# Optimization experiments

Hardware: AMD Instinct MI355X
Metric: run time of the kernel (lower is better)

Reference implementation:

```python
import math
import jax, jax.numpy as jnp
from jax import lax
import numpy as np


D_MODEL = 1024
BATCH = 16
SEQ = 2048
DEPTH = 1

D_MIX = D_MODEL
HEAD_DIM = 64
N_ATTN_HEADS = 8
N_KV_GROUPS = 2
HEADS_PER_GROUP = N_ATTN_HEADS // N_KV_GROUPS
D_ATTN = N_ATTN_HEADS * HEAD_DIM
D_KV = N_KV_GROUPS * HEAD_DIM
N_BRANCH = 3
D_CONV = D_MIX - D_ATTN
CONV_WIDTH = 3
CMP_BLOCK = 32
CMP_STRIDE = 16
CMP_HIDDEN = 256
SEL_BLOCK = 64
SEL_TOPK = 16
N_LOCAL_FORCED = 2
WINDOW = 512
Q_CHUNK = 32
N_BUCKETS = 32
MAX_DISTANCE = 128
D_FF = -(-(8 * D_MODEL // 3) // 256) * 256
D_IN_PROJ = D_ATTN + 6 * D_KV + N_BRANCH * N_ATTN_HEADS + 3 * D_CONV
EPS = 1e-6
NEG_INF = -1e30
FORCED_SCORE = 1e6


def rms_norm(x, gain):
    x32 = x.astype(jnp.float32)
    y = x32 * lax.rsqrt(jnp.mean(x32 * x32, axis=-1, keepdims=True) + EPS)
    return y.astype(x.dtype) * gain


def t5_bucket(rel):
    n = jnp.maximum(rel, 0)
    max_exact = N_BUCKETS // 2
    nf = jnp.maximum(n, 1).astype(jnp.float32)
    large = max_exact + (jnp.log(nf / max_exact) / math.log(MAX_DISTANCE / max_exact)
                         * (N_BUCKETS - max_exact)).astype(jnp.int32)
    return jnp.where(n < max_exact, n, jnp.minimum(large, N_BUCKETS - 1))


def head_bias(table, rel):
    b = table[t5_bucket(rel)]
    return jnp.moveaxis(b, -1, 0).reshape((N_KV_GROUPS, HEADS_PER_GROUP) + tuple(rel.shape))


def masked_softmax(logits, mask):
    logits = jnp.where(mask, logits.astype(jnp.float32), NEG_INF)
    p = jax.nn.softmax(logits, axis=-1)
    return p * jnp.any(mask, axis=-1, keepdims=True)


def nsa_mixer(q, k_c, v_c, k_s, v_s, k_w, v_w, gate_logits, q_gain, k_cmp_gain, k_sel_gain,
              k_win_gain, cmp_pos_k, cmp_pos_v, w_ck1, w_ck2, w_cv1, w_cv2, rel_bias_table):
    bsz, seq = q.shape[0], q.shape[1]
    G, HPG, DH = N_KV_GROUPS, HEADS_PER_GROUP, HEAD_DIM
    scale = DH ** -0.5
    t_pos = np.arange(seq)

    q = rms_norm(q.reshape(bsz, seq, G, HPG, DH), q_gain).transpose(0, 2, 3, 1, 4)

    def kv_heads(a):
        return a.reshape(bsz, seq, G, DH).transpose(0, 2, 1, 3)

    n_cmp = (seq - CMP_BLOCK) // CMP_STRIDE + 1
    cmp_start = np.arange(n_cmp) * CMP_STRIDE
    cmp_end = cmp_start + CMP_BLOCK - 1
    cmp_idx = cmp_start[:, None] + np.arange(CMP_BLOCK)[None, :]

    def compress(a, pos_emb, w1, w2):
        blocks = kv_heads(a)[:, :, cmp_idx] + pos_emb
        flat = blocks.reshape(bsz, G, n_cmp, CMP_BLOCK * DH)
        return jnp.dot(jax.nn.silu(jnp.dot(flat, w1)), w2)

    kc = rms_norm(compress(k_c, cmp_pos_k, w_ck1, w_ck2), k_cmp_gain)
    vc = compress(v_c, cmp_pos_v, w_cv1, w_cv2)
    rel_c = t_pos[:, None] - cmp_end[None, :]
    logits_c = jnp.einsum('bghsd,bgnd->bghsn', q, kc) * scale + head_bias(rel_bias_table, rel_c)
    p_c = masked_softmax(logits_c, jnp.asarray(rel_c >= 0))
    o_c = jnp.einsum('bghsn,bgnd->bghsd', p_c.astype(vc.dtype), vc)

    n_sel = seq // SEL_BLOCK
    top_k = min(SEL_TOPK, n_sel)
    sel_start = np.arange(n_sel) * SEL_BLOCK
    overlap = np.clip(np.minimum(cmp_end[:, None], sel_start[None, :] + SEL_BLOCK - 1)
                      - np.maximum(cmp_start[:, None], sel_start[None, :]) + 1, 0, None) / CMP_STRIDE
    p_slc = jnp.einsum('bghsn,nj->bgsj', p_c, jnp.asarray(overlap, jnp.float32))
    dist_blk = (t_pos // SEL_BLOCK)[:, None] - np.arange(n_sel)[None, :]
    valid = dist_blk >= 0
    forced = (np.arange(n_sel)[None, :] == 0) | (valid & (dist_blk < N_LOCAL_FORCED))
    score = jnp.where(valid, jnp.where(forced, FORCED_SCORE, p_slc), NEG_INF)
    sel_idx = lax.top_k(score, top_k)[1]

    k_blocks = rms_norm(kv_heads(k_s), k_sel_gain).reshape(bsz, G, n_sel, SEL_BLOCK, DH)
    v_blocks = kv_heads(v_s).reshape(bsz, G, n_sel, SEL_BLOCK, DH)
    tab_g = rel_bias_table.reshape(N_BUCKETS, G, HPG)
    b_ar = jnp.arange(bsz)[:, None, None, None]
    g_ar = jnp.arange(G)[None, :, None, None]
    n_tok = top_k * SEL_BLOCK

    pad = ((0, 0), (0, 0), (WINDOW, 0), (0, 0))
    kwin = jnp.pad(rms_norm(kv_heads(k_w), k_win_gain), pad)
    vwin = jnp.pad(kv_heads(v_w), pad)
    span = WINDOW + Q_CHUNK
    rel_w = WINDOW + np.arange(Q_CHUNK)[:, None] - np.arange(span)[None, :]
    bias_w = head_bias(rel_bias_table, rel_w)

    def chunk(ci):
        s0 = ci * Q_CHUNK
        t_q = s0 + jnp.arange(Q_CHUNK)
        qc = lax.dynamic_slice_in_dim(q, s0, Q_CHUNK, axis=3)
        idx = lax.dynamic_slice_in_dim(sel_idx, s0, Q_CHUNK, axis=2)
        kg = k_blocks[b_ar, g_ar, idx].reshape(bsz, G, Q_CHUNK, n_tok, DH)
        vg = v_blocks[b_ar, g_ar, idx].reshape(bsz, G, Q_CHUNK, n_tok, DH)
        key_pos = (idx[..., None] * SEL_BLOCK + jnp.arange(SEL_BLOCK)).reshape(bsz, G, Q_CHUNK, n_tok)
        rel_s = t_q[None, None, :, None] - key_pos
        bias_s = jnp.moveaxis(tab_g[t5_bucket(rel_s), g_ar], -1, 2)
        logits_s = jnp.einsum('bghqd,bgqkd->bghqk', qc, kg) * scale + bias_s
        p_s = masked_softmax(logits_s, (rel_s >= 0)[:, :, None])
        o_s = jnp.einsum('bghqk,bgqkd->bghqd', p_s.astype(vg.dtype), vg)
        kw = lax.dynamic_slice_in_dim(kwin, s0, span, axis=2)
        vw = lax.dynamic_slice_in_dim(vwin, s0, span, axis=2)
        key_pos_w = s0 - WINDOW + jnp.arange(span)
        rel = t_q[:, None] - key_pos_w[None, :]
        mask_w = (rel >= 0) & (rel < WINDOW) & (key_pos_w[None, :] >= 0)
        logits_w = jnp.einsum('bghqd,bgkd->bghqk', qc, kw) * scale + bias_w
        p_w = masked_softmax(logits_w, mask_w)
        o_w = jnp.einsum('bghqk,bgkd->bghqd', p_w.astype(vw.dtype), vw)
        return o_s, o_w

    o_s, o_w = lax.map(chunk, jnp.arange(seq // Q_CHUNK))

    def unchunk(o):
        return jnp.moveaxis(o, 0, 3).reshape(bsz, G, HPG, seq, DH)

    gates = jax.nn.sigmoid(gate_logits.reshape(bsz, seq, G, HPG, N_BRANCH)).transpose(0, 2, 3, 1, 4)
    o = gates[..., 0:1] * o_c + gates[..., 1:2] * unchunk(o_s) + gates[..., 2:3] * unchunk(o_w)
    return o.transpose(0, 3, 1, 2, 4).reshape(bsz, seq, D_ATTN)


def short_conv_mixer(b_gate, c_gate, xt, conv_w):
    seq = xt.shape[1]
    u = c_gate * xt
    u_pad = jnp.pad(u, ((0, 0), (CONV_WIDTH - 1, 0), (0, 0)))
    conv = sum(u_pad[:, k:k + seq] * conv_w[k] for k in range(CONV_WIDTH))
    return b_gate * conv


def swiglu(h, w1, w3, w2):
    return jnp.dot(jax.nn.silu(jnp.dot(h, w1)) * jnp.dot(h, w3), w2)


def setup_inputs(seed: int = 0) -> dict:
    key = jax.random.key(seed)
    ks = jax.random.split(key, 25)
    L = DEPTH

    def nrm(k, shape, s):
        return jax.random.normal(k, shape, jnp.float32) * s

    def gain(k, shape):
        return 1.0 + nrm(k, shape, 0.02)

    return {
        "x": nrm(ks[0], (BATCH, SEQ, D_MODEL), 1.0),
        "c": nrm(ks[1], (BATCH, D_MODEL), 1.0),
        "w_ada": nrm(ks[2], (L, D_MODEL, 6 * D_MODEL), 0.5 * D_MODEL ** -0.5),
        "b_ada": nrm(ks[3], (L, 6 * D_MODEL), 0.02),
        "norm1_gain": gain(ks[4], (L, D_MODEL)),
        "w_in": nrm(ks[5], (L, D_MODEL, D_IN_PROJ), D_MODEL ** -0.5),
        "q_gain": gain(ks[6], (L, HEAD_DIM)),
        "k_cmp_gain": gain(ks[7], (L, HEAD_DIM)),
        "k_sel_gain": gain(ks[8], (L, HEAD_DIM)),
        "k_win_gain": gain(ks[9], (L, HEAD_DIM)),
        "cmp_pos_k": nrm(ks[10], (L, CMP_BLOCK, HEAD_DIM), 0.1),
        "cmp_pos_v": nrm(ks[11], (L, CMP_BLOCK, HEAD_DIM), 0.1),
        "w_ck1": nrm(ks[12], (L, CMP_BLOCK * HEAD_DIM, CMP_HIDDEN), (CMP_BLOCK * HEAD_DIM) ** -0.5),
        "w_ck2": nrm(ks[13], (L, CMP_HIDDEN, HEAD_DIM), CMP_HIDDEN ** -0.5),
        "w_cv1": nrm(ks[14], (L, CMP_BLOCK * HEAD_DIM, CMP_HIDDEN), (CMP_BLOCK * HEAD_DIM) ** -0.5),
        "w_cv2": nrm(ks[15], (L, CMP_HIDDEN, HEAD_DIM), CMP_HIDDEN ** -0.5),
        "rel_bias_table": nrm(ks[16], (N_BUCKETS, N_ATTN_HEADS), 0.5),
        "conv_w": nrm(ks[17], (L, CONV_WIDTH, D_CONV), CONV_WIDTH ** -0.5),
        "attn_out_gain": gain(ks[18], (L, D_ATTN)),
        "conv_out_gain": gain(ks[19], (L, D_CONV)),
        "w_out": nrm(ks[20], (L, D_MIX, D_MODEL), D_MIX ** -0.5),
        "norm2_gain": gain(ks[21], (L, D_MODEL)),
        "w_ff1": nrm(ks[22], (L, D_MODEL, D_FF), D_MODEL ** -0.5),
        "w_ff3": nrm(ks[23], (L, D_MODEL, D_FF), D_MODEL ** -0.5),
        "w_ff2": nrm(ks[24], (L, D_FF, D_MODEL), D_FF ** -0.5),
    }


def reference(x, c, w_ada, b_ada, norm1_gain, w_in, q_gain, k_cmp_gain, k_sel_gain, k_win_gain,
              cmp_pos_k, cmp_pos_v, w_ck1, w_ck2, w_cv1, w_cv2, rel_bias_table, conv_w,
              attn_out_gain, conv_out_gain, w_out, norm2_gain, w_ff1, w_ff3, w_ff2):
    split_points = np.cumsum([D_ATTN] + [D_KV] * 6 + [N_BRANCH * N_ATTN_HEADS] + [D_CONV] * 3)[:-1].tolist()
    for layer in range(DEPTH):
        mod = jnp.dot(jax.nn.silu(c), w_ada[layer]) + b_ada[layer]
        shift1, scale1, gate1, shift2, scale2, gate2 = jnp.split(mod[:, None, :], 6, axis=-1)

        h = rms_norm(x, norm1_gain[layer]) * (1 + scale1) + shift1
        proj = jnp.dot(h, w_in[layer])
        q, k_c, v_c, k_s, v_s, k_w, v_w, gate_logits, b_gate, c_gate, xt = jnp.split(proj, split_points, axis=-1)
        y_attn = nsa_mixer(q, k_c, v_c, k_s, v_s, k_w, v_w, gate_logits, q_gain[layer],
                           k_cmp_gain[layer], k_sel_gain[layer], k_win_gain[layer],
                           cmp_pos_k[layer], cmp_pos_v[layer], w_ck1[layer], w_ck2[layer],
                           w_cv1[layer], w_cv2[layer], rel_bias_table)
        y_conv = short_conv_mixer(b_gate, c_gate, xt, conv_w[layer])
        y = jnp.concatenate([rms_norm(y_attn, attn_out_gain[layer]),
                             rms_norm(y_conv, conv_out_gain[layer])], axis=-1)
        x = x + gate1 * jnp.dot(y, w_out[layer])

        h2 = rms_norm(x, norm2_gain[layer]) * (1 + scale2) + shift2
        x = x + gate2 * swiglu(h2, w_ff1[layer], w_ff3[layer], w_ff2[layer])
    return x
```

## Files before the change

### kernel.hip

```cpp
#include <hip/hip_runtime.h>
#include <cstdio>
#include <cstdint>

constexpr int DM = 1024, NB = 16, SEQ = 2048, MTOK = NB * SEQ, HD = 64, NH = 8;
constexpr int NPROJ = 2840, DFF = 2816, NCMP = 127;
constexpr float EPSF = 1e-6f;

typedef _Float16 h16;
typedef _Float16 h16x4 __attribute__((ext_vector_type(4)));
typedef _Float16 h16x8 __attribute__((ext_vector_type(8)));
typedef __bf16 bf16x8_t __attribute__((ext_vector_type(8)));

constexpr size_t MiB = 1u << 20;
constexpr size_t WS_CTL = 0;
constexpr size_t WS_MOD = 1 * MiB;
constexpr size_t WS_BIAS13 = 1 * MiB + 512 * 1024;
constexpr size_t WS_SSQ2 = 2 * MiB;
constexpr size_t WS_KCNH = 4 * MiB;
constexpr size_t WS_KCNL = 4 * MiB + 512 * 1024;
constexpr size_t WS_VCC = 5 * MiB;
constexpr size_t WS_GATES = 6 * MiB;
constexpr size_t WS_A1H = 40 * MiB, WS_A1L = 104 * MiB;
constexpr size_t WS_QH = 168 * MiB, WS_QL = 200 * MiB;
constexpr size_t WS_KCH = 232 * MiB, WS_KCL = 240 * MiB, WS_VC = 248 * MiB, WS_KS = 256 * MiB, WS_VS = 264 * MiB, WS_KW = 272 * MiB, WS_VW = 280 * MiB;
// ... 354 lines not shown
                    }
                    *(h16x8*)(X1 + (size_t)row * 1024 + col) = xh;
                    *(h16x8*)(A2 + (size_t)row * 1024 + col) = ah;
                }
            }
        }
#pragma unroll
        for (int ai = 0; ai < 2; ++ai)
#pragma unroll
            for (int m = 0; m < 4; ++m) {
                float s = ss[ai][m];
                s += __shfl_xor(s, 16); s += __shfl_xor(s, 32);
                if (fq == 0) SSQ[(size_t)(u.pm * 256 + 128 * ai + 64 * wr + 16 * m + fr) * 16 + u.pn * 4 + wc] = s;
            }
    }
};
DEVI void ph_outproj_fast(const Params& P, unsigned char* lds_raw) {
    fg::Gemm g{(const h16*)(P.ws + WS_Y), nullptr, (const h16*)(P.ws + WS_WOUT), MTOK, 1024, 1024, 1024, (size_t)128 * 1024 * 2, 1024};
    fg::StaticOrder S; S.init(MTOK, 1024, gridDim.x, blockIdx.x);
    EF_outproj E{&P};
    fg::gemm_phase<EF_outproj>((FG_LAS unsigned char*)lds_raw, g, S, E);
}

struct EF_inproj {
    static constexpr bool PERM = true;
    const Params* P;
    DEVI void operator()(const fg::f32x4 (&acc)[2][2][4][2], const fg::Unit& u, int wr, int wc, int fr, int fq) const {
        const Params& p = *P;
        const int pn = u.pn;
        if (pn < 5) {
            const int gi = 4 * pn + wc;
            const int kind = gi < 8 ? 0 : 1 + ((gi - 8) >> 1), g = gi & 1;
            const bool normed = (kind == 0 || kind == 3 || kind == 5);
            const float qsc = kind == 0 ? 0.125f * 1.4426950408889634f : 1.f;
            const float* gn = kind == 0 ? p.q_gain : kind == 3 ? p.k_sel_gain : p.k_win_gain;
            fg::f32x4 gv[2][2];
#pragma unroll
            for (int bj = 0; bj < 2; ++bj)
#pragma unroll
                for (int n = 0; n < 2; ++n) gv[bj][n] = normed ? *(const fg::f32x4*)(gn + 32 * bj + 8 * fq + 4 * n) : (fg::f32x4){1.f, 1.f, 1.f, 1.f};
            h16* base = (h16*)(p.ws + (kind == 0 ? WS_QH : kind == 1 ? WS_KCH : kind == 2 ? WS_VC : kind == 3 ? WS_KS : kind == 4 ? WS_VS : kind == 5 ? WS_KW : WS_VW));
#pragma unroll
            for (int ai = 0; ai < 2; ++ai)
#pragma unroll
                for (int m = 0; m < 4; ++m) {
                    const int row = u.pm * 256 + 128 * ai + 64 * wr + 16 * m + fr;
                    float ss = 0.f;
#pragma unroll
                    for (int bj = 0; bj < 2; ++bj)
#pragma unroll
                        for (int n = 0; n < 2; ++n) { const fg::f32x4 v = acc[ai][bj][m][n]; ss += (v[0] * v[0] + v[1] * v[1]) + (v[2] * v[2] + v[3] * v[3]); }
                    ss += __shfl_xor(ss, 16); ss += __shfl_xor(ss, 32);
                    const float rstd = normed ? rsqrtf(ss * (1.f / 64.f) + EPSF) : 1.f;
                    h16* dst = kind == 0 ? base + (size_t)row * 512 + gi * 64 : base + ((size_t)((row >> 11) * 2 + g) * 2048 + (row & 2047)) * 64;
#pragma unroll
                    for (int bj = 0; bj < 2; ++bj) {
                        h16x8 o;
                        if (kind == 4 || kind == 6) {
                            bf16x8_t ob;
#pragma unroll
                            for (int n = 0; n < 2; ++n)
#pragma unroll
                                for (int i = 0; i < 4; ++i) ob[4 * n + i] = (__bf16)acc[ai][bj][m][n][i];
                            o = __builtin_bit_cast(h16x8, ob);
                        } else {
#pragma unroll
                            for (int n = 0; n < 2; ++n)
#pragma unroll
                                for (int i = 0; i < 4; ++i) o[4 * n + i] = (h16)(acc[ai][bj][m][n][i] * (rstd * qsc) * gv[bj][n][i]);
                        }
                        *(h16x8*)(dst + 32 * bj + 8 * fq) = o;
                    }
                }
        } else if (pn < 11) {
            h16* BCX = (h16*)(p.ws + WS_BCX);
#pragma unroll
            for (int ai = 0; ai < 2; ++ai)
#pragma unroll
                for (int m = 0; m < 4; ++m) {
                    const int row = u.pm * 256 + 128 * ai + 64 * wr + 16 * m + fr;
#pragma unroll
                    for (int bj = 0; bj < 2; ++bj) {
                        h16x8 o;
#pragma unroll
                        for (int n = 0; n < 2; ++n)
#pragma unroll
                            for (int i = 0; i < 4; ++i) o[4 * n + i] = (h16)acc[ai][bj][m][n][i];
                        *(h16x8*)(BCX + (size_t)row * 1536 + 256 * (pn - 5) + 128 * bj + 32 * wc + 8 * fq) = o;
                    }
                }
        } else {
            if (wc == 0 && fq < 3) {
                float* GA = (float*)(p.ws + WS_GATES);
#pragma unroll
                for (int ai = 0; ai < 2; ++ai)
#pragma unroll
                    for (int m = 0; m < 4; ++m) {
                        const int row = u.pm * 256 + 128 * ai + 64 * wr + 16 * m + fr;
#pragma unroll
                        for (int n = 0; n < 2; ++n) *(fg::f32x4*)(GA + (size_t)row * 24 + 8 * fq + 4 * n) = acc[ai][0][m][n];
                    }
            }
        }
    }
};
DEVI void ph_inproj_fast(const Params& P, unsigned char* lds_raw) {
    fg::Gemm g{(const h16*)(P.ws + WS_A1H), nullptr, (const h16*)(P.ws + WS_WIN), MTOK, 3072, 1024, 1024, (size_t)128 * 1024 * 2, 1024};
    fg::StaticOrder S; S.init(MTOK, 3072, gridDim.x, blockIdx.x);
    EF_inproj E{&P};
    fg::gemm_phase<EF_inproj>((FG_LAS unsigned char*)lds_raw, g, S, E);
}

constexpr size_t WS_SH2H = 140 * MiB;
constexpr size_t WS_HIDP = 104 * MiB;
struct EF_compress {
    static constexpr bool PERM = false;
    const Params* P;
    DEVI void operator()(const fg::f32x4 (&acc)[2][2][4][2], const fg::Unit& u, int wr, int wc, int fr, int fq) const {
        const Params& p = *P;
        float* HID = (float*)(p.ws + WS_HIDP) + (size_t)(u.pn >> 1) * 4096 * 512 + 256 * (u.pn & 1);
#pragma unroll
        for (int bj = 0; bj < 2; ++bj)
#pragma unroll
            for (int n = 0; n < 2; ++n) {
                const int col = 128 * bj + 32 * wc + 16 * n + 4 * fq;
#pragma unroll
                for (int ai = 0; ai < 2; ++ai)
#pragma unroll
                    for (int m = 0; m < 4; ++m) {
                        const int row = u.pm * 256 + 128 * ai + 64 * wr + 16 * m + fr;
                        *(fg::f32x4*)(HID + (size_t)row * 512 + col) = acc[ai][bj][m][n];
                    }
            }
    }
};
DEVI void ph_compress_fast(const Params& P, unsigned char* lds_raw) {
    fg::Gemm g{(const h16*)(P.ws + WS_KCH), (const h16*)(P.ws + WS_VC), (const h16*)(P.ws + WS_WC1), 4096, 2048, 512, 1024, (size_t)2048 * 64 * 2, 2048};
    fg::StaticOrder S; S.init(4096, 2048, gridDim.x, blockIdx.x);
    EF_compress E{&P};
    fg::gemm_phase<EF_compress>((FG_LAS unsigned char*)lds_raw, g, S, E);
}
struct EF_bias13 {
    static constexpr bool PERM = true;
    const Params* P;
    DEVI void operator()(const fg::f32x4 (&acc)[2][2][4][2], const fg::Unit& u, int wr, int wc, int fr, int fq) const {
        if (wr != 0) return;
        float* bias13 = (float*)(P->ws + WS_BIAS13) + fr * 5632 + 128 * u.pn + 32 * wc + 8 * fq;
#pragma unroll
        for (int n = 0; n < 2; ++n) { *(fg::f32x4*)(bias13 + 4 * n) = acc[0][0][0][n]; *(fg::f32x4*)(bias13 + 2816 + 4 * n) = acc[0][1][0][n]; }
    }
};
DEVI void ph_bias13_gemm(const Params& P, unsigned char* lds_raw) {
    fg::Gemm g{(const h16*)(P.ws + WS_SH2H), nullptr, (const h16*)(P.ws + WS_W13), 256, 5632, 1024, 1024, (size_t)128 * 1024 * 2, 1024};
    const bool wide = gridDim.x >= 150;
    const int G = wide ? 22 : (int)gridDim.x, c = wide ? (int)blockIdx.x - 128 : (int)blockIdx.x;
    if (c < 0 || c >= G) return;
    fg::StaticOrder S; S.init(256, 5632, G, c);
    EF_bias13 E{&P};
    fg::gemm_phase<EF_bias13>((FG_LAS unsigned char*)lds_raw, g, S, E);
}
constexpr size_t WS_MODP = 37 * MiB;
constexpr size_t WS_POSBP = 9 * MiB + 64 * 1024;
DEVI void fma16(float (&acc)[16], const float* s, float w) {
    const float4 s0 = *(const float4*)(s), s1 = *(const float4*)(s + 4), s2 = *(const float4*)(s + 8), s3 = *(const float4*)(s + 12);
    acc[0] += s0.x * w; acc[1] += s0.y * w; acc[2] += s0.z * w; acc[3] += s0.w * w; acc[4] += s1.x * w; acc[5] += s1.y * w; acc[6] += s1.z * w; acc[7] += s1.w * w;
    acc[8] += s2.x * w; acc[9] += s2.y * w; acc[10] += s2.z * w; acc[11] += s2.w * w; acc[12] += s3.x * w; acc[13] += s3.y * w; acc[14] += s3.z * w; acc[15] += s3.w * w;
}
DEVI void ph_prep2(const Params& P, float* lds) {
    const int tid = threadIdx.x, blk = blockIdx.x;
    if (blk < 96) {
        const int ks = blk & 7, jc = blk >> 3;
        float* sT = lds;
        for (int i = tid; i < 2048; i += 512) { const int kk = i >> 4, b = i & 15; sT[i] = siluf(P.c[b * 1024 + ks * 128 + kk]); }
        __syncthreads();
        const int j = jc * 512 + tid;
        float acc[16];
#pragma unroll
        for (int b = 0; b < 16; ++b) acc[b] = 0.f;
        const float* w = P.w_ada + (size_t)(ks * 128) * 6144 + j;
#pragma unroll 1
        for (int k0 = 0; k0 < 128; k0 += 16) {
            float wv32[16];
#pragma unroll
            for (int kk = 0; kk < 16; ++kk) wv32[kk] = w[(size_t)(k0 + kk) * 6144];
#pragma unroll
            for (int kk = 0; kk < 16; ++kk) { fma16(acc, sT + (k0 + kk) * 16, wv32[kk]); if ((kk & 3) == 3) __builtin_amdgcn_sched_barrier(0); }
        }
        float* modp = (float*)(P.ws + WS_MODP);
#pragma unroll
        for (int b = 0; b < 16; ++b) modp[(size_t)(ks * 16 + b) * 6144 + j] = acc[b];
        __syncthreads();
    } else if (blk < 112) {
        const int ks = blk - 96, which = tid >> 8, j = tid & 255;
        const float* w1 = (which ? P.w_cv1 : P.w_ck1) + (size_t)(ks * 128) * 256 + j;
        const float* pos = (which ? P.cmp_pos_v : P.cmp_pos_k) + ks * 128;
        float acc = 0.f;
#pragma unroll 1
        for (int k0 = 0; k0 < 128; k0 += 16) {
            float wv32[16];
#pragma unroll
            for (int kk = 0; kk < 16; ++kk) wv32[kk] = w1[(size_t)(k0 + kk) * 256];
#pragma unroll
            for (int kk = 0; kk < 16; ++kk) acc += pos[k0 + kk] * wv32[kk];
        }
        ((float*)(P.ws + WS_POSBP))[ks * 512 + tid] = acc;
    }
    const int lane = tid & 63, wv = tid >> 6, gw = blockIdx.x * 8 + wv, GW = gridDim.x * 8;
    float* scr = lds + wv * 4096;
    constexpr int I_IN = 16 * 96, I_OUT = 16 * 32, I_13 = 16 * 176, I_2 = 44 * 32, I_C = 32 * 16, NIT = I_IN + I_OUT + I_13 + I_2 + I_C;
    for (int it = gw; it < NIT; it += GW) {
        int r = it;
        if (r < I_IN) { transpose_item(SrcWin{P.w_in}, 1024, (h16*)(P.ws + WS_WIN), scr, r, 96, lane); continue; } r -= I_IN;
        if (r < I_OUT) { transpose_item(SrcWout{P.w_out, P.attn_out_gain, P.conv_out_gain}, 1024, (h16*)(P.ws + WS_WOUT), scr, r, 32, lane); continue; } r -= I_OUT;
        if (r < I_13) { transpose_item(SrcW13{P.w_ff1, P.w_ff3}, 1024, (h16*)(P.ws + WS_W13), scr, r, 176, lane); continue; } r -= I_13;
        if (r < I_2) { transpose_item(SrcW2{P.w_ff2}, DFF, (h16*)(P.ws + WS_W2), scr, r, 32, lane); continue; } r -= I_2;
        transpose_item(SrcWc1{P.w_ck1, P.w_cv1}, 2048, (h16*)(P.ws + WS_WC1), scr, r, 16, lane);
    }
}
DEVI void ph_norm1_2(const Params& P, float* lds) {
    const int tid = threadIdx.x, lane = tid & 63, wv = tid >> 6, blk = blockIdx.x;
    const float* modp = (const float*)(P.ws + WS_MODP);
    float* mod = (float*)(P.ws + WS_MOD);
    h16* A1H = (h16*)(P.ws + WS_A1H);
    for (int rg = blk; rg < 256; rg += gridDim.x) {
        const int b = rg >> 4, sl = rg & 15;
        float* ms = lds;
        for (int i = tid; i < 2048; i += 512) { float v = P.b_ada[i];
#pragma unroll
            for (int ks = 0; ks < 8; ++ks) v += modp[(size_t)(ks * 16 + b) * 6144 + i];
            ms[i] = v; }
        if (tid < 384) { const int j = sl * 384 + tid; float v = P.b_ada[j];
#pragma unroll
            for (int ks = 0; ks < 8; ++ks) v += modp[(size_t)(ks * 16 + b) * 6144 + j];
            mod[b * 6144 + j] = v;
            if (j >= 3072 && j < 4096) ((h16*)(P.ws + WS_SH2H))[b * 1024 + j - 3072] = (h16)v; }
        __syncthreads();
        for (int r = wv * 16; r < wv * 16 + 16; r += 8) {
            float4 v[8][4];
#pragma unroll
            for (int rr = 0; rr < 8; ++rr) { const float* xr = P.x + (size_t)(rg * 128 + r + rr) * 1024;
#pragma unroll
                for (int j = 0; j < 4; ++j) { const fg::f32x4 t = __builtin_nontemporal_load((const fg::f32x4*)(xr + 256 * j + 4 * lane)); v[rr][j] = make_float4(t[0], t[1], t[2], t[3]); } }
#pragma unroll
            for (int rr = 0; rr < 8; ++rr) {
                const int row = rg * 128 + r + rr;
                float s = 0.f;
#pragma unroll
                for (int j = 0; j < 4; ++j) s += v[rr][j].x * v[rr][j].x + v[rr][j].y * v[rr][j].y + v[rr][j].z * v[rr][j].z + v[rr][j].w * v[rr][j].w;
                const float rstd = rsqrtf(wsum(s) * (1.f / 1024.f) + EPSF);
#pragma unroll
                for (int j = 0; j < 4; ++j) {
                    const int k = 256 * j + 4 * lane;
                    const float4 g = *(const float4*)(P.norm1_gain + k);
                    const float4 sh = *(const float4*)(ms + k);
                    const float4 sc = *(const float4*)(ms + 1024 + k);
                    h16x4 hi;
                    hi[0] = (h16)(v[rr][j].x * rstd * g.x * (1.f + sc.x) + sh.x);
                    hi[1] = (h16)(v[rr][j].y * rstd * g.y * (1.f + sc.y) + sh.y);
                    hi[2] = (h16)(v[rr][j].z * rstd * g.z * (1.f + sc.z) + sh.z);
                    hi[3] = (h16)(v[rr][j].w * rstd * g.w * (1.f + sc.w) + sh.w);
                    *(h16x4*)(A1H + (size_t)row * 1024 + k) = hi;
                }
            }
        }
        __syncthreads();
    }
    if (blk == 88) {
        const float* pp = (const float*)(P.ws + WS_POSBP);
        float v = 0.f;
#pragma unroll
        for (int ks = 0; ks < 16; ++ks) v += pp[ks * 512 + tid];
        ((float*)(P.ws + WS_POSB))[tid] = v;
    }
}
constexpr int CW_CONVQ = 64;
DEVI void ph_conv2(const Params& P, float* lds) {
    const int lane = threadIdx.x & 63, wv = threadIdx.x >> 6;
    const h16* BCX = (const h16*)(P.ws + WS_BCX);
    h16* Y = (h16*)(P.ws + WS_Y);
    unsigned* ticket = (unsigned*)(P.ws + WS_CTL) + CW_CONVQ;
    volatile unsigned* slot = (volatile unsigned*)lds;
    const int c = lane * 8;
    float cw[3][8];
#pragma unroll
    for (int k = 0; k < 3; ++k)
#pragma unroll
        for (int i = 0; i < 8; ++i) cw[k][i] = P.conv_w[k * 512 + c + i];
    for (;;) {
        __syncthreads();
        if (threadIdx.x == 0) slot[0] = __hip_atomic_fetch_add(ticket, 1u, __ATOMIC_RELAXED, __HIP_MEMORY_SCOPE_AGENT);
        __syncthreads();
        const unsigned chunk = slot[0];
        if (chunk >= MTOK / 64) break;
        const int rowb = chunk * 64 + wv * 8, tb = rowb & 2047;
        const h16* rb = BCX + (size_t)rowb * 1536;
        float um1[8], um2[8];
        {
            h16x8 ca = {}, xa = {}, cb = {}, xb = {};
            if (tb >= 1) { ca = *(const h16x8*)(rb - 1536 + 512 + c); xa = *(const h16x8*)(rb - 1536 + 1024 + c); }
            if (tb >= 2) { cb = *(const h16x8*)(rb - 3072 + 512 + c); xb = *(const h16x8*)(rb - 3072 + 1024 + c); }
#pragma unroll
            for (int i = 0; i < 8; ++i) { um1[i] = (float)ca[i] * (float)xa[i]; um2[i] = (float)cb[i] * (float)xb[i]; }
        }
#pragma unroll
        for (int half = 0; half < 2; ++half) {
            h16x8 bgv[4], cv[4], xv[4];
#pragma unroll
            for (int j = 0; j < 4; ++j) { const h16* r2 = rb + (size_t)(half * 4 + j) * 1536; bgv[j] = *(const h16x8*)(r2 + c); cv[j] = *(const h16x8*)(r2 + 512 + c); xv[j] = *(const h16x8*)(r2 + 1024 + c); }
#pragma unroll
            for (int j = 0; j < 4; ++j) {
                float y[8], ssq = 0.f;
#pragma unroll
                for (int i = 0; i < 8; ++i) {
                    const float u0 = (float)cv[j][i] * (float)xv[j][i];
                    y[i] = (float)bgv[j][i] * (um2[i] * cw[0][i] + um1[i] * cw[1][i] + u0 * cw[2][i]);
                    um2[i] = um1[i]; um1[i] = u0;
                    ssq += y[i] * y[i];
                }
                const float rstd = rsqrtf(wsum(ssq) * (1.f / 512.f) + EPSF);
                h16x8 o;
#pragma unroll
                for (int i = 0; i < 8; ++i) o[i] = (h16)(y[i] * rstd);
                *(h16x8*)(Y + (size_t)(rowb + half * 4 + j) * 1024 + 512 + c) = o;
            }
        }
    }
}
DEVI void ph_compress2b(const Params& P, float* lds) {
    const int tid = threadIdx.x, lane = tid & 63, wv = tid >> 6;
    const int which = blockIdx.x & 1, nbw = (gridDim.x + 1 - which) >> 1, bw = blockIdx.x >> 1;
    const float* w2 = which ? P.w_cv2 : P.w_ck2;
    for (int i = tid; i < 4096; i += 512) *(float4*)(lds + 4 * i) = *(const float4*)(w2 + 4 * i);
    __syncthreads();
    const float* HID = (const float*)(P.ws + WS_HIDP);
    const float* posb = (const float*)(P.ws + WS_POSB);
    h16* dst = (h16*)(P.ws + (which ? WS_VCC : WS_KCNH));
    const float gain = P.k_cmp_gain[lane];
    for (int r = bw * 8 + wv; r < 4096; r += nbw * 8) {
        float o = 0.f;
        if ((r & 127) < 127) {
            float4 h4 = *(const float4*)(posb + 256 * which + 4 * lane);
#pragma unroll
            for (int ks = 0; ks < 4; ++ks) { const float4 t = *(const float4*)(HID + (size_t)ks * 4096 * 512 + (size_t)r * 512 + 256 * which + 4 * lane); h4.x += t.x; h4.y += t.y; h4.z += t.z; h4.w += t.w; }
            h4.x = silu_fast(h4.x); h4.y = silu_fast(h4.y); h4.z = silu_fast(h4.z); h4.w = silu_fast(h4.w);
#pragma unroll
            for (int jj = 0; jj < 64; ++jj) {
                o += __builtin_bit_cast(float, __builtin_amdgcn_readlane(__builtin_bit_cast(int, h4.x), jj)) * lds[(4 * jj + 0) * 64 + lane];
                o += __builtin_bit_cast(float, __builtin_amdgcn_readlane(__builtin_bit_cast(int, h4.y), jj)) * lds[(4 * jj + 1) * 64 + lane];
                o += __builtin_bit_cast(float, __builtin_amdgcn_readlane(__builtin_bit_cast(int, h4.z), jj)) * lds[(4 * jj + 2) * 64 + lane];
                o += __builtin_bit_cast(float, __builtin_amdgcn_readlane(__builtin_bit_cast(int, h4.w), jj)) * lds[(4 * jj + 3) * 64 + lane];
            }
            if (which == 0) o = o * rsqrtf(wsum(o * o) * (1.f / 64.f) + EPSF) * gain;
        }
        if (which) { const __bf16 ob = (__bf16)o; dst[(size_t)r * 64 + lane] = __builtin_bit_cast(h16, ob); } else dst[(size_t)r * 64 + lane] = (h16)o;
    }
}

namespace fa {
#define FA_LAS __attribute__((address_space(3)))
typedef float f32x16 __attribute__((ext_vector_type(16)));
typedef short s16x4 __attribute__((ext_vector_type(4)));
typedef short s16x8 __attribute__((ext_vector_type(8)));
constexpr float LOG2E = 1.4426950408889634f, NEGBIG = -30000.f, THR = 8.f;
constexpr int STAGE_B = 32768, L_BIAS = 65536, L_OT = 69632  , L_SLAB = 69632,
              L_SELM = 135168, L_SSQ = 135424, L_CB = 141568, OST_PITCH = 1040;

struct TileSrc { const h16 *k0, *k1, *v0, *v1; };
struct WaveCtx { int hi; int koff[4]; int voff; int dk, dv; FA_LAS const float* brow; };
DEVI void tile_dma(const TileSrc& S, int key0, FA_LAS unsigned char* st, const WaveCtx& W, int wv) {
    const size_t ko = (size_t)key0 * 64 + W.dk, vo = (size_t)key0 * 64 + W.dv;
    __builtin_amdgcn_global_load_lds((const unsigned*)(S.k0 + ko), (FA_LAS unsigned*)(st + wv * 1024), 16, 0, 0);
    __builtin_amdgcn_global_load_lds((const unsigned*)(S.k1 + ko), (FA_LAS unsigned*)(st + 8192 + wv * 1024), 16, 0, 0);
    __builtin_amdgcn_global_load_lds((const unsigned*)(S.v0 + vo), (FA_LAS unsigned*)(st + 16384 + wv * 1024), 16, 0, 0);
    __builtin_amdgcn_global_load_lds((const unsigned*)(S.v1 + vo), (FA_LAS unsigned*)(st + 24576 + wv * 1024), 16, 0, 0);
}
DEVI float max3f(float a, float b, float c) { float r; asm("v_max3_f32 %0, %1, %2, %3" : "=v"(r) : "v"(a), "v"(b), "v"(c)); return r; }

template <bool LOOKUP, bool EMASK, int RELMUL, int PSB>
DEVI void tile_step(FA_LAS const unsigned char* Kt, FA_LAS const unsigned char* Vt, const WaveCtx& W, const h16x8 (&qf)[4], f32x16 (&O)[2], float& mhat, float& lsum,
                    float cinit, int relb, int klo, int khi, f32x16& pA, f32x16& pB) {
    f32x16 p0, p1;
    {
        h16x8 kf[8];
#pragma unroll
        for (int s = 0; s < 4; ++s) { kf[2 * s] = *(FA_LAS const h16x8*)(Kt + W.koff[s]); kf[2 * s + 1] = *(FA_LAS const h16x8*)(Kt + 4096 + W.koff[s]); }
#pragma unroll
        for (int r = 0; r < 16; ++r) { p0[r] = cinit; p1[r] = cinit; }
        __builtin_amdgcn_sched_barrier(0);
        __builtin_amdgcn_s_setprio(1);
        p0 = __builtin_amdgcn_mfma_f32_32x32x16_f16(kf[0], qf[0], p0, 0, 0, 0);
        p1 = __builtin_amdgcn_mfma_f32_32x32x16_f16(kf[1], qf[0], p1, 0, 0, 0);
#pragma unroll
        for (int s = 1; s < 4; ++s) {
            p0 = __builtin_amdgcn_mfma_f32_32x32x16_f16(kf[2 * s], qf[s], p0, 0, 0, 0);
            p1 = __builtin_amdgcn_mfma_f32_32x32x16_f16(kf[2 * s + 1], qf[s], p1, 0, 0, 0);
        }
        __builtin_amdgcn_s_setprio(0);
    }
    const unsigned vb = (unsigned)(uintptr_t)Vt + (unsigned)W.voff;
    s16x4 vlo[8], vhi[8];
#pragma unroll
    for (int i = 0; i < 8; ++i) {
        asm volatile("ds_read_b64_tr_b16 %0, %1 offset:%c2" : "=&v"(vlo[i]) : "v"(vb), "i"((i >> 2) * 4096 + ((i >> 1) & 1) * 2048 + (i & 1) * 256) : "memory");
        asm volatile("ds_read_b64_tr_b16 %0, %1 offset:%c2" : "=&v"(vhi[i]) : "v"(vb), "i"((i >> 2) * 4096 + ((i >> 1) & 1) * 2048 + (i & 1) * 256 + 1024) : "memory");
    }
    if (LOOKUP) {
        const int relh = relb - RELMUL * 4 * W.hi;
#pragma unroll
        for (int r = 0; r < 16; ++r) {
            const int kc = (r & 3) + 8 * (r >> 2);
            int i0 = relh - RELMUL * kc;
            i0 = i0 < 0 ? 0 : (i0 > 127 ? 127 : i0);
            p0[r] += W.brow[i0];
        }
        __builtin_amdgcn_sched_barrier(0);
#pragma unroll
        for (int r = 0; r < 16; ++r) {
            const int kc = (r & 3) + 8 * (r >> 2);
            int i1 = relh - RELMUL * (kc + 32);
            i1 = i1 < 0 ? 0 : (i1 > 127 ? 127 : i1);
            p1[r] += W.brow[i1];
        }
    }
    if (EMASK) {
// ... 163 lines not shown
            gunion = __builtin_amdgcn_readfirstlane(gunion); uall = __builtin_amdgcn_readfirstlane(uall);
        }
#pragma unroll
        for (int r = 0; r < 16; ++r) { OtL[r * 64] = O[0][r]; OtL[(16 + r) * 64] = O[1][r]; }
    }
    {
        const size_t kb = (size_t)b * 2 * 2048 * 64;
        TileSrc S{(const h16*)(P.ws + WS_KS) + kb, (const h16*)(P.ws + WS_KS) + kb + 2048 * 64, (const h16*)(P.ws + WS_VS) + kb, (const h16*)(P.ws + WS_VS) + kb + 2048 * 64};
        f32x16 O[2];
#pragma unroll
        for (int r = 0; r < 16; ++r) { O[0][r] = 0.f; O[1][r] = 0.f; }
        float mhat = ((FA_LAS const float*)(lds + L_CB))[8 + wv], lsum = 0.f;
        branch_loop<1>(uall, S, lds, W, qf, O, mhat, lsum, g, wv, tq, bt, 0, lmask, gunion);
        const float lt = lsum + __shfl_xor(lsum, 32);
        const float sc = gts[32 + q] / lt;
#pragma unroll
        for (int r = 0; r < 16; ++r) { OtL[r * 64] += sc * O[0][r]; OtL[(16 + r) * 64] += sc * O[1][r]; }
    }
    {
        const size_t kb = (size_t)b * 2 * 2048 * 64;
        TileSrc S{(const h16*)(P.ws + WS_KW) + kb, (const h16*)(P.ws + WS_KW) + kb + 2048 * 64, (const h16*)(P.ws + WS_VW) + kb, (const h16*)(P.ws + WS_VW) + kb + 2048 * 64};
        f32x16 O[2];
#pragma unroll
        for (int r = 0; r < 16; ++r) { O[0][r] = 0.f; O[1][r] = 0.f; }
        float mhat = ((FA_LAS const float*)(lds + L_CB))[16 + wv], lsum = 0.f;
        const int jlo = q0 >= 511 ? (q0 - 511) >> 6 : 0;
        const unsigned wmask = ((2u << bt) - 1u) & ~((1u << jlo) - 1u);
        branch_loop<2>(wmask, S, lds, W, qf, O, mhat, lsum, g, wv, tq, bt, q0 >= 511 ? jlo : -1, 0u, 0u);
        const float lt = lsum + __shfl_xor(lsum, 32);
        const float sc = gts[64 + q] / lt;
        float ss = 0.f;
#pragma unroll
        for (int r = 0; r < 16; ++r) { O[0][r] = OtL[r * 64] + sc * O[0][r]; O[1][r] = OtL[(16 + r) * 64] + sc * O[1][r]; ss += O[0][r] * O[0][r] + O[1][r] * O[1][r]; }
        ss += __shfl_xor(ss, 32);
        int tid2 = threadIdx.x; asm volatile("" : "+v"(tid2));
        const int q2 = tid2 & 31, hi2 = (tid2 >> 5) & 1;
        FA_LAS float* ssq = (FA_LAS float*)(lds + L_SSQ);
        if (hi2 == 0) ssq[wv * 32 + q2] = ss;
        __syncthreads();
        float tot = 0.f;
#pragma unroll
        for (int w = 0; w < 8; ++w) tot += ssq[w * 32 + q2];
        const float rstd = rsqrtf(tot * (1.f / 512.f) + EPSF);
#pragma unroll
        for (int db = 0; db < 2; ++db)
#pragma unroll
            for (int g4 = 0; g4 < 4; ++g4) {
                h16x4 o;
#pragma unroll
                for (int i = 0; i < 4; ++i) o[i] = (h16)(O[db][4 * g4 + i] * rstd);
                *(FA_LAS h16x4*)(lds + q2 * OST_PITCH + (wv * 64 + 32 * db + 8 * g4 + 4 * hi2) * 2) = o;
            }
        __syncthreads();
        h16* Y = (h16*)(P.ws + WS_Y);
#pragma unroll
        for (int i = 0; i < 4; ++i) {
            const int cid = tid2 + 512 * i, rw = cid >> 6, cc = cid & 63;
            const h16x8 v = *(FA_LAS const h16x8*)(lds + rw * OST_PITCH + cc * 16);
            *(h16x8*)(Y + (size_t)(row0 + rw) * 1024 + cc * 8) = v;
        }
        __syncthreads();
    }
}

DEVI void attn_phase(const Params& P, unsigned char* lds_raw) {
    FA_LAS unsigned char* lds = (FA_LAS unsigned char*)lds_raw;
    FA_LAS float* bias = (FA_LAS float*)(lds + L_BIAS);
    for (int i = threadIdx.x; i < 8 * 128; i += 512) { const int h = i >> 7, n = i & 127; bias[i] = P.rel_bias[t5_bucket(n) * 8 + h] * LOG2E; }
    if (threadIdx.x < 24) {
        const int br = threadIdx.x >> 3, h = threadIdx.x & 7;
        const float* kg = br == 0 ? P.k_cmp_gain : br == 1 ? P.k_sel_gain : P.k_win_gain;
        float gq = 0.f, gk = 0.f, tb = 0.f;
        for (int d = 0; d < 64; ++d) { gq = fmaxf(gq, fabsf(P.q_gain[d])); gk = fmaxf(gk, fabsf(kg[d])); }
        for (int n = 0; n < 32; ++n) tb = fmaxf(tb, fabsf(P.rel_bias[n * 8 + h]));
        ((FA_LAS float*)(lds + L_CB))[threadIdx.x] = LOG2E * (8.f * gq * gk + tb) + 0.5f;
    }
    __syncthreads();
    if (gridDim.x == 256) {
        const int x = blockIdx.x & 7, m = blockIdx.x >> 3;
#pragma unroll 1
        for (int i = 0; i < 4; ++i) attn_unit(P, lds, 2 * x + (i >> 1), (i & 1) ? m : 63 - m);
    } else {
#pragma unroll 1
        for (int u = blockIdx.x; u < 1024; u += gridDim.x) attn_unit(P, lds, u >> 6, u & 63);
    }
}
}

#define LAS __attribute__((address_space(3)))
#define XB_TMO      128
#define XB_XCNT(j)  (256  + 64 * (j))
#define XB_XSUB(j)  (1280 + 64 * (j))
#define XB_XGEN(j)  (2304 + 64 * (j))
#define XB_TOP      3328
#define XB_TOPGEN   3392
#define XCD_BAR_WORDS 3456
#define XB_SPIN_CAP (1u << 22)
__device__ __forceinline__ unsigned xb_ld(unsigned* p)              { return __hip_atomic_load(p, __ATOMIC_RELAXED, __HIP_MEMORY_SCOPE_AGENT); }
__device__ __forceinline__ unsigned xb_add(unsigned* p, unsigned v) { return __hip_atomic_fetch_add(p, v, __ATOMIC_RELAXED, __HIP_MEMORY_SCOPE_AGENT); }
__device__ __forceinline__ unsigned xb_xcc_id() { return (unsigned)__builtin_amdgcn_s_getreg((3 << 11) | 20) & 0xFu; }
#define XB_SPIN(cond, bar) do { unsigned _sp = 0; while (cond) { __builtin_amdgcn_s_sleep(1); \
    if ((++_sp & 255u) == 0u) { if (xb_ld(&(bar)[XB_TMO])) break; if (_sp > XB_SPIN_CAP) { atomicAdd(&(bar)[XB_TMO], 1u); break; } } } } while (0)
struct XcdBarrier { unsigned* bar; unsigned x; volatile LAS unsigned* st; };
__device__ __forceinline__ XcdBarrier xcd_barrier_post(unsigned* bar, volatile LAS unsigned* st) {
    XcdBarrier b; b.bar = bar; b.x = xb_xcc_id(); b.st = st;
    if (threadIdx.x == 0) (void)xb_add(&bar[XB_XCNT(b.x)], 1u);
    return b;
}
__device__ __forceinline__ void xcd_barrier_complete(unsigned* bar, unsigned x, unsigned& nloc, unsigned& nx) {
    const unsigned G = gridDim.x * gridDim.y * gridDim.z;
    unsigned sum, cnt, mine, sp = 0u;
    for (;;) {
        sum = 0u; cnt = 0u; mine = 0u;
#pragma unroll
        for (unsigned j = 0; j < 16; ++j) { const unsigned c = xb_ld(&bar[XB_XCNT(j)]); sum += c; cnt += (c > 0u) ? 1u : 0u; mine = (j == x) ? c : mine; }
        if (sum == G) break;
        __builtin_amdgcn_s_sleep(1);
        if ((++sp & 255u) == 0u) { if (xb_ld(&bar[XB_TMO])) break; if (sp > XB_SPIN_CAP) { atomicAdd(&bar[XB_TMO], 1u); break; } }
    }
    nloc = mine > 0u ? mine : 1u; nx = cnt > 0u ? cnt : 1u;
}
__device__ __forceinline__ void xcd_barrier(const XcdBarrier& b) {
    asm volatile("s_waitcnt vmcnt(0)" ::: "memory");
    __syncthreads();
    if (threadIdx.x == 0) {
        unsigned* bar = b.bar;
        __builtin_amdgcn_s_waitcnt(0);
        unsigned nloc = b.st[0], nx = b.st[1];
        if (nloc == 0u) { xcd_barrier_complete(bar, b.x, nloc, nx); b.st[0] = nloc; b.st[1] = nx; }
        const unsigned old = xb_add(&bar[XB_XSUB(b.x)], 1u);
        const unsigned gen = old / nloc;
        if (old + 1u == (gen + 1u) * nloc) {
            __builtin_amdgcn_fence(__ATOMIC_RELEASE, "agent");
            asm volatile("s_waitcnt vmcnt(0)" ::: "memory");
            const unsigned og = xb_add(&bar[XB_TOP], 1u);
            const unsigned tg = og / nx;
            if (og + 1u == (tg + 1u) * nx) xb_add(&bar[XB_TOPGEN], 1u);
            else XB_SPIN(xb_ld(&bar[XB_TOPGEN]) == tg, bar);
            __builtin_amdgcn_fence(__ATOMIC_ACQUIRE, "agent");
            xb_add(&bar[XB_XGEN(b.x)], 1u);
            asm volatile("s_waitcnt vmcnt(0)" ::: "memory");
        } else {
            XB_SPIN(xb_ld(&bar[XB_XGEN(b.x)]) == gen, bar);
            __builtin_amdgcn_fence(__ATOMIC_ACQUIRE, "agent");
            asm volatile("s_waitcnt vmcnt(0)" ::: "memory");
        }
    }
    __syncthreads();
}

constexpr int LDS_BYTES = 147456;
constexpr int MISC_OFF = 147456 - 256;
constexpr size_t CTL_ZERO_BYTES = 64 * 1024;
constexpr int CW_CMPF = 128;
constexpr int CW_BAR = 4096;
struct Args { Params P; int ph_lo, ph_hi, li, pad; };
__global__ void __launch_bounds__(512, 2) mega_fwd(Args a) {
    extern __shared__ __attribute__((aligned(16))) unsigned char lds_raw[];
    float* lds = (float*)lds_raw;
    const Params& P = a.P;
    volatile LAS unsigned* MISC = (volatile LAS unsigned*)((LAS unsigned char*)lds_raw + MISC_OFF);
    if (threadIdx.x < 32) MISC[threadIdx.x] = 0u;
    __syncthreads();
    XcdBarrier bar = xcd_barrier_post((unsigned*)(P.ws + WS_CTL) + CW_BAR + a.li * XCD_BAR_WORDS, MISC + 8);
    const int lo = a.ph_lo, hi = a.ph_hi;
#define IN(k) (lo <= (k) && (k) < hi)
#define SEAM(k) do { if (IN(k) && IN((k) + 1)) xcd_barrier(bar); } while (0)
#ifdef ONLY_ATTN
    fa::attn_phase(P, lds_raw); return;
#endif
    if (IN(0)) ph_prep2(P, lds);
    SEAM(0);
#ifdef PROBE_BARS
    for (int i = 0; i < PROBE_BARS; ++i) xcd_barrier(bar);
#endif
    if (IN(1)) ph_norm1_2(P, lds);
    SEAM(1);
    if (IN(2)) ph_inproj_fast(P, lds_raw);
    SEAM(2);
    if (IN(3)) {
        unsigned* cflag = (unsigned*)(P.ws + WS_CTL) + CW_CMPF + a.li * 64;
        ph_compress_fast(P, lds_raw);
        const unsigned ncmp = gridDim.x < 128u ? gridDim.x : 128u;
        if (blockIdx.x < ncmp && threadIdx.x == 0) { __builtin_amdgcn_fence(__ATOMIC_RELEASE, "agent"); asm volatile("s_waitcnt vmcnt(0)" ::: "memory"); xb_add(cflag, 1u); }
        ph_bias13_gemm(P, lds_raw);
        ph_conv2(P, lds);
        if (threadIdx.x == 0) { XB_SPIN(xb_ld(cflag) < ncmp, bar.bar); __builtin_amdgcn_fence(__ATOMIC_ACQUIRE, "agent"); asm volatile("s_waitcnt vmcnt(0)" ::: "memory"); }
        __syncthreads();
        ph_compress2b(P, lds);
    }
    SEAM(3);
    if (IN(4)) fa::attn_phase(P, lds_raw);
    SEAM(4);
    if (IN(5)) ph_outproj_fast(P, lds_raw);
    SEAM(5);
    if (IN(6)) ph_ffn1_fast(P, lds_raw);
    SEAM(6);
    if (IN(7)) ph_ffn2_fast(P, lds_raw);
#undef IN
#undef SEAM
}

#ifndef N_LAUNCHES
#define N_LAUNCHES 1
#endif
extern "C" void kernel_launch(void* const* d_in, const int* in_sizes, int n_in, void* d_out, int out_size, void* d_ws, size_t ws_size, hipStream_t stream) {
    static int grid = 0;
    if (grid == 0) {
        if (n_in != 25 || out_size != MTOK * DM || ws_size < WS_END) { fprintf(stderr, "kernel_launch: unexpected shapes n_in %d out %d ws %zu\n", n_in, out_size, ws_size); grid = -1; return; }
        int dev = 0, cus = 0, per_cu = 0;
        if (hipGetDevice(&dev) != hipSuccess || hipDeviceGetAttribute(&cus, hipDeviceAttributeMultiprocessorCount, dev) != hipSuccess) { grid = -1; return; }
        if (hipFuncSetAttribute((const void*)mega_fwd, hipFuncAttributeMaxDynamicSharedMemorySize, LDS_BYTES) != hipSuccess) { fprintf(stderr, "kernel_launch: hipFuncSetAttribute failed\n"); grid = -1; return; }
        if (hipOccupancyMaxActiveBlocksPerMultiprocessor(&per_cu, (const void*)mega_fwd, 512, LDS_BYTES) != hipSuccess || per_cu < 1) { fprintf(stderr, "kernel_launch: occupancy query says %d\n", per_cu); per_cu = 1; }
        (void)hipGetLastError();
        grid = cus;
    }
    if (grid < 0) return;
    (void)hipMemsetAsync((char*)d_ws + WS_CTL, 0, CTL_ZERO_BYTES, stream);
    Args a{};
    const float** pp = (const float**)&a.P;
    for (int i = 0; i < 25; ++i) pp[i] = (const float*)d_in[i];
    a.P.out = (float*)d_out;
    a.P.ws = (unsigned char*)d_ws;
#ifdef PROBE_TWICE
    { a.li = 0; a.ph_lo = 0; a.ph_hi = 8; hipLaunchKernelGGL(mega_fwd, dim3(grid), dim3(512), LDS_BYTES, stream, a);
      (void)hipMemsetAsync((char*)d_ws + WS_CTL, 0, 4096, stream);
      a.li = 1; hipLaunchKernelGGL(mega_fwd, dim3(grid), dim3(512), LDS_BYTES, stream, a); return; }
#endif
#ifdef PROBE_PH
    { const int k = PROBE_PH;
      a.ph_lo = 0; a.ph_hi = k + 1; hipLaunchKernelGGL(mega_fwd, dim3(grid), dim3(512), LDS_BYTES, stream, a);
      a.li = 1; a.ph_lo = k; a.ph_hi = k + 1; hipLaunchKernelGGL(mega_fwd, dim3(grid), dim3(512), LDS_BYTES, stream, a);
      a.li = 2; a.ph_lo = k + 1; a.ph_hi = 8; if (k + 1 < 8) hipLaunchKernelGGL(mega_fwd, dim3(grid), dim3(512), LDS_BYTES, stream, a); return; }
#endif
    if (N_LAUNCHES == 1) { a.ph_lo = 0; a.ph_hi = 8; hipLaunchKernelGGL(mega_fwd, dim3(grid), dim3(512), LDS_BYTES, stream, a); }
    else for (int ph = 0; ph < 8; ++ph) { a.ph_lo = ph; a.ph_hi = ph + 1; hipLaunchKernelGGL(mega_fwd, dim3(grid), dim3(512), LDS_BYTES, stream, a); }
}
```

Before: 1.141 ms.

## Rebalance prep work across all blocks and replace compress flag with barrier

The ada-modulation GEMV is split into 192 smaller k-slices and the positional-bias GEMV into 64 slices, so all 256 blocks take part in the prep phase. Weight transposes are partitioned between the two block groups, and norm1 reduces 16 partial sums with vectorised loads. The per-block compress completion flag is replaced by a full cross-XCD barrier before compress2b, and bias13 is restricted to blocks 128–149. The gridDim.x==256 specialisation means other grid sizes take a fallback path, and bias13 now assumes at least 150 blocks.

New measurement: 1.125 ms. No clear change (-1.3%).

```diff
diff --git a/kernel.hip b/kernel.hip
--- a/kernel.hip
+++ b/kernel.hip
@@ -530,14 +530,11 @@
 };
 DEVI void ph_bias13_gemm(const Params& P, unsigned char* lds_raw) {
     fg::Gemm g{(const h16*)(P.ws + WS_SH2H), nullptr, (const h16*)(P.ws + WS_W13), 256, 5632, 1024, 1024, (size_t)128 * 1024 * 2, 1024};
-    const bool wide = gridDim.x >= 150;
-    const int G = wide ? 22 : (int)gridDim.x, c = wide ? (int)blockIdx.x - 128 : (int)blockIdx.x;
-    if (c < 0 || c >= G) return;
-    fg::StaticOrder S; S.init(256, 5632, G, c);
+    fg::StaticOrder S; S.init(256, 5632, 22, (int)blockIdx.x - 128);
     EF_bias13 E{&P};
     fg::gemm_phase<EF_bias13>((FG_LAS unsigned char*)lds_raw, g, S, E);
 }
-constexpr size_t WS_MODP = 37 * MiB;
+constexpr size_t WS_MODP = 144 * MiB;
 constexpr size_t WS_POSBP = 9 * MiB + 64 * 1024;
 DEVI void fma16(float (&acc)[16], const float* s, float w) {
     const float4 s0 = *(const float4*)(s), s1 = *(const float4*)(s + 4), s2 = *(const float4*)(s + 8), s3 = *(const float4*)(s + 12);
@@ -546,47 +543,52 @@
 }
 DEVI void ph_prep2(const Params& P, float* lds) {
     const int tid = threadIdx.x, blk = blockIdx.x;
-    if (blk < 96) {
-        const int ks = blk & 7, jc = blk >> 3;
-        float* sT = lds;
-        for (int i = tid; i < 2048; i += 512) { const int kk = i >> 4, b = i & 15; sT[i] = siluf(P.c[b * 1024 + ks * 128 + kk]); }
+    const int lane = tid & 63, wv = tid >> 6;
+    if (gridDim.x == 256 ? blk < 192 : true) {
+        for (int task = blk; task < 192; task += (gridDim.x == 256 ? 192 : gridDim.x)) {
+            const int ks = task & 15, jc = task >> 4;
+            float* sT = lds;
+            __syncthreads();
+            for (int i = tid; i < 1024; i += 512) { const int kk = i >> 4, b = i & 15; sT[i] = siluf(P.c[b * 1024 + ks * 64 + kk]); }
+            __syncthreads();
+            const int j = jc * 512 + tid;
+            float acc[16];
+#pragma unroll
+            for (int b = 0; b < 16; ++b) acc[b] = 0.f;
+            const float* w = P.w_ada + (size_t)(ks * 64) * 6144 + j;
+#pragma unroll 1
+            for (int k0 = 0; k0 < 64; k0 += 32) {
+                float wv32[32];
+#pragma unroll
+                for (int kk = 0; kk < 32; ++kk) wv32[kk] = w[(size_t)(k0 + kk) * 6144];
+#pragma unroll
+                for (int kk = 0; kk < 32; ++kk) { fma16(acc, sT + (k0 + kk) * 16, wv32[kk]); if ((kk & 3) == 3) __builtin_amdgcn_sched_barrier(0); }
+            }
+            float* modp = (float*)(P.ws + WS_MODP);
+#pragma unroll
+            for (int b = 0; b < 16; ++b) modp[(size_t)(ks * 16 + b) * 6144 + j] = acc[b];
+        }
         __syncthreads();
-        const int j = jc * 512 + tid;
-        float acc[16];
-#pragma unroll
-        for (int b = 0; b < 16; ++b) acc[b] = 0.f;
-        const float* w = P.w_ada + (size_t)(ks * 128) * 6144 + j;
-#pragma unroll 1
-        for (int k0 = 0; k0 < 128; k0 += 16) {
-            float wv32[16];
-#pragma unroll
-            for (int kk = 0; kk < 16; ++kk) wv32[kk] = w[(size_t)(k0 + kk) * 6144];
-#pragma unroll
-            for (int kk = 0; kk < 16; ++kk) { fma16(acc, sT + (k0 + kk) * 16, wv32[kk]); if ((kk & 3) == 3) __builtin_amdgcn_sched_barrier(0); }
-        }
-        float* modp = (float*)(P.ws + WS_MODP);
-#pragma unroll
-        for (int b = 0; b < 16; ++b) modp[(size_t)(ks * 16 + b) * 6144 + j] = acc[b];
-        __syncthreads();
-    } else if (blk < 112) {
-        const int ks = blk - 96, which = tid >> 8, j = tid & 255;
-        const float* w1 = (which ? P.w_cv1 : P.w_ck1) + (size_t)(ks * 128) * 256 + j;
-        const float* pos = (which ? P.cmp_pos_v : P.cmp_pos_k) + ks * 128;
-        float acc = 0.f;
-#pragma unroll 1
-        for (int k0 = 0; k0 < 128; k0 += 16) {
-            float wv32[16];
-#pragma unroll
-            for (int kk = 0; kk < 16; ++kk) wv32[kk] = w1[(size_t)(k0 + kk) * 256];
-#pragma unroll
-            for (int kk = 0; kk < 16; ++kk) acc += pos[k0 + kk] * wv32[kk];
-        }
-        ((float*)(P.ws + WS_POSBP))[ks * 512 + tid] = acc;
-    }
-    const int lane = tid & 63, wv = tid >> 6, gw = blockIdx.x * 8 + wv, GW = gridDim.x * 8;
+    }
+    if (gridDim.x == 256 ? blk >= 192 : true) {
+        for (int ks = (gridDim.x == 256 ? blk - 192 : blk); ks < 64; ks += (gridDim.x == 256 ? 64 : gridDim.x)) {
+            const int which = tid >> 8, j = tid & 255;
+            const float* w1 = (which ? P.w_cv1 : P.w_ck1) + (size_t)(ks * 32) * 256 + j;
+            const float* pos = (which ? P.cmp_pos_v : P.cmp_pos_k) + ks * 32;
+            float wv32[32], acc = 0.f;
+#pragma unroll
+            for (int kk = 0; kk < 32; ++kk) wv32[kk] = w1[(size_t)kk * 256];
+#pragma unroll
+            for (int kk = 0; kk < 32; ++kk) acc += pos[kk] * wv32[kk];
+            ((float*)(P.ws + WS_POSBP))[ks * 512 + tid] = acc;
+        }
+    }
     float* scr = lds + wv * 4096;
     constexpr int I_IN = 16 * 96, I_OUT = 16 * 32, I_13 = 16 * 176, I_2 = 44 * 32, I_C = 32 * 16, NIT = I_IN + I_OUT + I_13 + I_2 + I_C;
-    for (int it = gw; it < NIT; it += GW) {
+    int it0, its, ite;
+    if (gridDim.x == 256) { if (blk < 192) { it0 = blk * 8 + wv; its = 1536; ite = 4608; } else { it0 = 4608 + (blk - 192) * 8 + wv; its = 512; ite = NIT; } }
+    else { it0 = blk * 8 + wv; its = gridDim.x * 8; ite = NIT; }
+    for (int it = it0; it < ite; it += its) {
         int r = it;
         if (r < I_IN) { transpose_item(SrcWin{P.w_in}, 1024, (h16*)(P.ws + WS_WIN), scr, r, 96, lane); continue; } r -= I_IN;
         if (r < I_OUT) { transpose_item(SrcWout{P.w_out, P.attn_out_gain, P.conv_out_gain}, 1024, (h16*)(P.ws + WS_WOUT), scr, r, 32, lane); continue; } r -= I_OUT;
@@ -603,13 +605,20 @@
     for (int rg = blk; rg < 256; rg += gridDim.x) {
         const int b = rg >> 4, sl = rg & 15;
         float* ms = lds;
-        for (int i = tid; i < 2048; i += 512) { float v = P.b_ada[i];
-#pragma unroll
-            for (int ks = 0; ks < 8; ++ks) v += modp[(size_t)(ks * 16 + b) * 6144 + i];
-            ms[i] = v; }
+        {
+            float v4[4];
+#pragma unroll
+            for (int q = 0; q < 4; ++q) v4[q] = P.b_ada[tid + 512 * q];
+#pragma unroll
+            for (int ks = 0; ks < 16; ++ks)
+#pragma unroll
+                for (int q = 0; q < 4; ++q) v4[q] += modp[(size_t)(ks * 16 + b) * 6144 + tid + 512 * q];
+#pragma unroll
+            for (int q = 0; q < 4; ++q) ms[tid + 512 * q] = v4[q];
+        }
         if (tid < 384) { const int j = sl * 384 + tid; float v = P.b_ada[j];
 #pragma unroll
-            for (int ks = 0; ks < 8; ++ks) v += modp[(size_t)(ks * 16 + b) * 6144 + j];
+            for (int ks = 0; ks < 16; ++ks) v += modp[(size_t)(ks * 16 + b) * 6144 + j];
             mod[b * 6144 + j] = v;
             if (j >= 3072 && j < 4096) ((h16*)(P.ws + WS_SH2H))[b * 1024 + j - 3072] = (h16)v; }
         __syncthreads();
@@ -647,7 +656,7 @@
         const float* pp = (const float*)(P.ws + WS_POSBP);
         float v = 0.f;
 #pragma unroll
-        for (int ks = 0; ks < 16; ++ks) v += pp[ks * 512 + tid];
+        for (int ks = 0; ks < 64; ++ks) v += pp[ks * 512 + tid];
         ((float*)(P.ws + WS_POSB))[tid] = v;
     }
 }
@@ -1117,7 +1126,6 @@
 constexpr int LDS_BYTES = 147456;
 constexpr int MISC_OFF = 147456 - 256;
 constexpr size_t CTL_ZERO_BYTES = 64 * 1024;
-constexpr int CW_CMPF = 128;
 constexpr int CW_BAR = 4096;
 struct Args { Params P; int ph_lo, ph_hi, li, pad; };
 __global__ void __launch_bounds__(512, 2) mega_fwd(Args a) {
@@ -1143,17 +1151,7 @@
     SEAM(1);
     if (IN(2)) ph_inproj_fast(P, lds_raw);
     SEAM(2);
-    if (IN(3)) {
-        unsigned* cflag = (unsigned*)(P.ws + WS_CTL) + CW_CMPF + a.li * 64;
-        ph_compress_fast(P, lds_raw);
-        const unsigned ncmp = gridDim.x < 128u ? gridDim.x : 128u;
-        if (blockIdx.x < ncmp && threadIdx.x == 0) { __builtin_amdgcn_fence(__ATOMIC_RELEASE, "agent"); asm volatile("s_waitcnt vmcnt(0)" ::: "memory"); xb_add(cflag, 1u); }
-        ph_bias13_gemm(P, lds_raw);
-        ph_conv2(P, lds);
-        if (threadIdx.x == 0) { XB_SPIN(xb_ld(cflag) < ncmp, bar.bar); __builtin_amdgcn_fence(__ATOMIC_ACQUIRE, "agent"); asm volatile("s_waitcnt vmcnt(0)" ::: "memory"); }
-        __syncthreads();
-        ph_compress2b(P, lds);
-    }
+    if (IN(3)) { ph_compress_fast(P, lds_raw); if (blockIdx.x >= 128 && blockIdx.x < 150) ph_bias13_gemm(P, lds_raw); ph_conv2(P, lds); xcd_barrier(bar); ph_compress2b(P, lds); }
     SEAM(3);
     if (IN(4)) fa::attn_phase(P, lds_raw);
     SEAM(4);
```
